# Optimization experiments

Measured on AMD Instinct MI355X. Metric: run time of the kernel, lower is better.

The kernel has to match this reference:

```python
"""Hybrid diffusion / flow-matching backbone step: parallel head groups per layer
(GQA attention with qk-RMSNorm and 2-D axial rotary | short gated conv | multi-scale
pooling), each branch SiLU-gated (Mamba-block style), one combined input projection,
one output projection, adaLN shift/scale/gate modulation, context as an un-noised prefix.

Inputs:
  x_prompt (BATCH, SEQ, D_MODEL)            context tokens of new requests (group i)
  x_sample (DEC_BATCH, DEC_SEQ, D_MODEL)    noisy latent grid tokens (group ii)
  cache_k  (DEC_BATCH, DEPTH, PAST_LEN, N_KV_HEADS, HEAD_DIM)  cached context keys (qk-normed, no rotary)
  cache_v  (DEC_BATCH, DEPTH, PAST_LEN, N_KV_HEADS, HEAD_DIM)  cached context values
  c        (DEC_BATCH, D_MODEL)             conditioning vector of latent requests
  c_ctx    (D_MODEL,)                       learned constant conditioning of context tokens
  weights (stacked over DEPTH)
Output tuple:
  (y_prompt (BATCH, SEQ, D_MODEL),
   y_sample (DEC_BATCH, DEC_SEQ, D_MODEL),
   new_k    (BATCH, DEPTH, SEQ, N_KV_HEADS, HEAD_DIM),
   new_v    (BATCH, DEPTH, SEQ, N_KV_HEADS, HEAD_DIM))
"""
import jax, jax.numpy as jnp
from jax import lax
import numpy as np

D_MODEL = 1024
BATCH = 16
SEQ = 256
DEPTH = 2
DEC_BATCH = 4
DEC_SEQ = 2048
PAST_LEN = 256

GRID_W = 64
N_HEADS = 8
N_KV_HEADS = 2
HEAD_DIM = D_MODEL // 16
ATTN_W = N_HEADS * HEAD_DIM
KV_W = N_KV_HEADS * HEAD_DIM
CONV_W = D_MODEL // 4
POOL_W = D_MODEL // 4
POOL_WINDOWS = (2, 4, 8, 16)
POOL_GROUP = POOL_W // len(POOL_WINDOWS)
MIX_W = ATTN_W + CONV_W + POOL_W
SPLIT_SIZES = (ATTN_W, KV_W, KV_W, ATTN_W, CONV_W, CONV_W, CONV_W, CONV_W, POOL_W, POOL_W)
IN_W = sum(SPLIT_SIZES)
SPLIT_IDX = [int(i) for i in np.cumsum(SPLIT_SIZES)[:-1]]
CONV_K = 3
ROPE_THETA = 10000.0
Q_BLOCK = 128
EPS = 1e-6


def _rmsnorm(x, g):
    xf = x.astype(jnp.float32)
    y = xf * lax.rsqrt(jnp.mean(xf * xf, axis=-1, keepdims=True) + EPS)
    return (y * g.astype(jnp.float32)).astype(x.dtype)


def _rope_angles(n):
    rows = n // GRID_W
    row = jnp.repeat(jnp.arange(rows), GRID_W).astype(jnp.float32)
    col = jnp.tile(jnp.arange(GRID_W), rows).astype(jnp.float32)
    half = HEAD_DIM // 2
    inv = 1.0 / (ROPE_THETA ** (jnp.arange(0, half, 2, dtype=jnp.float32) / half))
    return row[:, None] * inv, col[:, None] * inv


def _rot(x, ang):
    xf = x.astype(jnp.float32)
    x1, x2 = jnp.split(xf, 2, axis=-1)
    cs = jnp.cos(ang)[None, :, None, :]
    sn = jnp.sin(ang)[None, :, None, :]
    return jnp.concatenate([x1 * cs - x2 * sn, x2 * cs + x1 * sn], axis=-1).astype(x.dtype)


def _apply_rope(x, angs):
    half = HEAD_DIM // 2
    return jnp.concatenate([_rot(x[..., :half], angs[0]), _rot(x[..., half:], angs[1])], axis=-1)


def _attend(q, k, v):
    B, S, H, D = q.shape
    KV = k.shape[2]
    G = H // KV
    nb = S // Q_BLOCK
    qb = q.reshape(B, nb, Q_BLOCK, KV, G, D).transpose(1, 0, 2, 3, 4, 5)
    scale = HEAD_DIM ** -0.5

    def one(qblk):
        s = jnp.einsum('bqkgd,btkd->bkgqt', qblk, k).astype(jnp.float32) * scale
        p = jax.nn.softmax(s, axis=-1)
        return jnp.einsum('bkgqt,btkd->bqkgd', p.astype(v.dtype), v)

    o = lax.map(one, qb)
    return o.transpose(1, 0, 2, 3, 4, 5).reshape(B, S, H * D)


def _short_conv(x, w, b):
    n = x.shape[1]
    xp = jnp.pad(x, ((0, 0), (1, 1), (0, 0)))
    return xp[:, 0:n] * w[0] + xp[:, 1:n + 1] * w[1] + xp[:, 2:n + 2] * w[2] + b


def _pool_mix(u, w_pool, scale):
    n = u.shape[1]
    uf = u.astype(jnp.float32)
    cs = jnp.concatenate([jnp.zeros_like(uf[:, :1]), jnp.cumsum(uf, axis=1)], axis=1)
    t = jnp.arange(n)
    outs = []
    for gi, win in enumerate(POOL_WINDOWS):
        sl = slice(gi * POOL_GROUP, (gi + 1) * POOL_GROUP)
        lo = jnp.clip(t - win // 2, 0, n - 1)
        hi = jnp.clip(t - win // 2 + win - 1, 0, n - 1)
        cnt = (hi - lo + 1).astype(jnp.float32)
        d = (cs[:, hi + 1, sl] - cs[:, lo, sl]) / cnt[None, :, None] - uf[:, :, sl]
        outs.append(jnp.einsum('bnc,cd->bnd', d.astype(u.dtype), w_pool[gi]))
    return jnp.concatenate(outs, axis=-1) * scale


def _layer(x, mod, norm_g, w_in, q_g, k_g, conv_w, conv_b, pool_w, pool_scale, w_out,
           angs, ctx_k, ctx_v):
    B, n, _ = x.shape
    shift, scl, gate = jnp.split(mod, 3, axis=-1)
    xn = _rmsnorm(x, norm_g) * (1 + scl) + shift
    proj = xn @ w_in
    q, k, v, z_a, h_c, b_c, c_c, z_c, u_p, z_p = jnp.split(proj, SPLIT_IDX, axis=-1)
    q = _rmsnorm(q.reshape(B, n, N_HEADS, HEAD_DIM), q_g)
    k = _rmsnorm(k.reshape(B, n, N_KV_HEADS, HEAD_DIM), k_g)
    v = v.reshape(B, n, N_KV_HEADS, HEAD_DIM)
    if angs is None:
        k_all, v_all = k, v
    else:
        q = _apply_rope(q, angs)
        k_all = jnp.concatenate([_apply_rope(k, angs), ctx_k], axis=1)
        v_all = jnp.concatenate([v, ctx_v], axis=1)
    attn = _attend(q, k_all, v_all) * jax.nn.silu(z_a)
    conv = b_c * _short_conv(c_c * h_c, conv_w, conv_b) * jax.nn.silu(z_c)
    pool = _pool_mix(u_p, pool_w, pool_scale) * jax.nn.silu(z_p)
    out = jnp.concatenate([attn, conv, pool], axis=-1) @ w_out
    return x + gate * out, k, v


def setup_inputs(seed: int = 0) -> dict:
    key = jax.random.key(seed)
    ks = jax.random.split(key, 20)
    f32 = jnp.float32
    nrm = lambda k, shape, s: jax.random.normal(k, shape, f32) * s
    return {
        "x_prompt": nrm(ks[0], (BATCH, SEQ, D_MODEL), 1.0),
        "x_sample": nrm(ks[1], (DEC_BATCH, DEC_SEQ, D_MODEL), 1.0),
        "cache_k": nrm(ks[2], (DEC_BATCH, DEPTH, PAST_LEN, N_KV_HEADS, HEAD_DIM), 1.0),
        "cache_v": nrm(ks[3], (DEC_BATCH, DEPTH, PAST_LEN, N_KV_HEADS, HEAD_DIM), 1.0),
        "c": nrm(ks[4], (DEC_BATCH, D_MODEL), 1.0),
        "c_ctx": nrm(ks[5], (D_MODEL,), 1.0),
        "norm_g": 1.0 + nrm(ks[6], (DEPTH, D_MODEL), 0.05),
        "w_ada": nrm(ks[7], (DEPTH, D_MODEL, 3 * D_MODEL), 0.5 * D_MODEL ** -0.5),
        "b_ada": nrm(ks[8], (DEPTH, 3 * D_MODEL), 0.02),
        "w_in": nrm(ks[9], (DEPTH, D_MODEL, IN_W), D_MODEL ** -0.5),
        "q_norm_g": 1.0 + nrm(ks[10], (DEPTH, HEAD_DIM), 0.05),
        "k_norm_g": 1.0 + nrm(ks[11], (DEPTH, HEAD_DIM), 0.05),
        "conv_w": nrm(ks[12], (DEPTH, CONV_K, CONV_W), CONV_K ** -0.5),
        "conv_b": nrm(ks[13], (DEPTH, CONV_W), 0.02),
        "pool_w": nrm(ks[14], (DEPTH, len(POOL_WINDOWS), POOL_GROUP, POOL_GROUP), POOL_GROUP ** -0.5),
        "pool_scale": 1.0 + nrm(ks[15], (DEPTH, POOL_W), 0.1),
        "w_out": nrm(ks[16], (DEPTH, MIX_W, D_MODEL), MIX_W ** -0.5),
        "final_g": 1.0 + nrm(ks[17], (D_MODEL,), 0.05),
    }


def reference(x_prompt, x_sample, cache_k, cache_v, c, c_ctx, norm_g, w_ada, b_ada, w_in,
              q_norm_g, k_norm_g, conv_w, conv_b, pool_w, pool_scale, w_out, final_g):
    h = x_prompt
    new_ks, new_vs = [], []
    for l in range(DEPTH):
        mod = (jax.nn.silu(c_ctx) @ w_ada[l] + b_ada[l])[None, None, :]
        h, k_l, v_l = _layer(h, mod, norm_g[l], w_in[l], q_norm_g[l], k_norm_g[l], conv_w[l],
                             conv_b[l], pool_w[l], pool_scale[l], w_out[l], None, None, None)
        new_ks.append(k_l)
        new_vs.append(v_l)
    y_prompt = _rmsnorm(h, final_g)
    new_k = jnp.stack(new_ks, axis=1)
    new_v = jnp.stack(new_vs, axis=1)

    angs = _rope_angles(x_sample.shape[1])
    z = x_sample
    for l in range(DEPTH):
        mod = (jax.nn.silu(c) @ w_ada[l] + b_ada[l])[:, None, :]
        z, _, _ = _layer(z, mod, norm_g[l], w_in[l], q_norm_g[l], k_norm_g[l], conv_w[l],
                         conv_b[l], pool_w[l], pool_scale[l], w_out[l], angs,
                         cache_k[:, l], cache_v[:, l])
    y_sample = _rmsnorm(z, final_g)
    return (y_prompt, y_sample, new_k, new_v)
```

## Files before the change

kernel.hip:

```cpp
#include <hip/hip_runtime.h>
#include <hip/hip_cooperative_groups.h>
#include <cstdint>
#include <cstdio>
namespace cg = cooperative_groups;

#define LAS __attribute__((address_space(3)))
typedef unsigned short bf16_t;
typedef short bf16x8 __attribute__((ext_vector_type(8)));
typedef short s16x4 __attribute__((ext_vector_type(4)));
typedef float f32x4 __attribute__((ext_vector_type(4)));
typedef float f32x16 __attribute__((ext_vector_type(16)));
typedef unsigned u32x4 __attribute__((ext_vector_type(4)));
typedef unsigned u32x2 __attribute__((ext_vector_type(2)));

constexpr int NTOK = 12288, NCTX = 4096, DM = 1024, INW = 2816;
constexpr size_t OUT_NK = 12582912, OUT_NV = 13631488;
constexpr float EPSF = 1e-6f;
constexpr float QSCALE = 0.125f * 1.4426950408889634f;

struct Params {
    const float *x_prompt, *x_sample, *cache_k, *cache_v, *c, *c_ctx, *norm_g, *w_ada, *b_ada, *w_in, *q_g, *k_g, *conv_w, *conv_b,
        *pool_w, *pool_scale, *w_out, *final_g;
    float* out;
    unsigned* bar;
// ... 10 lines not shown
    bf16_t* mix;
    int use_cg;
    int pad;
};

__device__ __forceinline__ unsigned pk_bf16(float lo, float hi) {
    unsigned r;
    asm("v_cvt_pk_bf16_f32 %0, %1, %2" : "=v"(r) : "v"(lo), "v"(hi));
    return r;
}
__device__ __forceinline__ float bf_lo(unsigned u) { return __uint_as_float(u << 16); }
__device__ __forceinline__ float bf_hi(unsigned u) { return __uint_as_float(u & 0xffff0000u); }
__device__ __forceinline__ float silu_f(float z) { return z / (1.0f + __expf(-z)); }
__device__ __forceinline__ f32x4 bf4_to_f32(const u32x2 u) { return (f32x4){bf_lo(u.x), bf_hi(u.x), bf_lo(u.y), bf_hi(u.y)}; }
__device__ __forceinline__ float max3_f(float a, float b, float c) { float r; asm("v_max3_f32 %0, %1, %2, %3" : "=v"(r) : "v"(a), "v"(b), "v"(c)); return r; }
__device__ __forceinline__ int otid() { int t = threadIdx.x; asm volatile("" : "+v"(t)); return t; }

#define XB_TMO 128
#define XB_XCNT(j) (256 + 64 * (j))
#define XB_XSUB(j) (1280 + 64 * (j))
#define XB_XGEN(j) (2304 + 64 * (j))
#define XB_TOP 3328
#define XB_TOPGEN 3392
#define XCD_BAR_WORDS 3456
#define XB_SPIN_CAP (1u << 20)

__device__ __forceinline__ unsigned xb_ld(unsigned* p) { return __hip_atomic_load(p, __ATOMIC_RELAXED, __HIP_MEMORY_SCOPE_AGENT); }
__device__ __forceinline__ unsigned xb_add(unsigned* p, unsigned v) { return __hip_atomic_fetch_add(p, v, __ATOMIC_RELAXED, __HIP_MEMORY_SCOPE_AGENT); }
__device__ __forceinline__ unsigned xb_xcc_id() { return (unsigned)__builtin_amdgcn_s_getreg((3 << 11) | 20) & 0xFu; }
#define XB_SPIN(cond, bar)                                                   \
    do {                                                                     \
        unsigned _sp = 0;                                                    \
        while (cond) {                                                       \
            __builtin_amdgcn_s_sleep(1);                                     \
            if ((++_sp & 255u) == 0u) {                                      \
                if (xb_ld(&(bar)[XB_TMO])) break;                            \
                if (_sp > XB_SPIN_CAP) { atomicAdd(&(bar)[XB_TMO], 1u); break; } \
            }                                                                \
        }                                                                    \
    } while (0)

struct XcdBarrier {
    unsigned* bar;
    unsigned x;
    volatile LAS unsigned* st;
};

__device__ __forceinline__ XcdBarrier xcd_barrier_post(unsigned* bar, volatile LAS unsigned* st) {
    XcdBarrier b;
    b.bar = bar;
    b.x = xb_xcc_id();
    b.st = st;
    if (threadIdx.x == 0) (void)xb_add(&bar[XB_XCNT(b.x)], 1u);
    return b;
}
__device__ __forceinline__ void xcd_barrier_complete(unsigned* bar, unsigned x, unsigned& nloc, unsigned& nx) {
    const unsigned G = gridDim.x * gridDim.y * gridDim.z;
    unsigned sum, cnt, mine, sp = 0u;
    for (;;) {
        sum = 0u; cnt = 0u; mine = 0u;
#pragma unroll
        for (unsigned j = 0; j < 16; ++j) {
            const unsigned c = xb_ld(&bar[XB_XCNT(j)]);
            sum += c; cnt += (c > 0u) ? 1u : 0u; mine = (j == x) ? c : mine;
        }
        if (sum == G) break;
        __builtin_amdgcn_s_sleep(1);
        if ((++sp & 255u) == 0u) {
            if (xb_ld(&bar[XB_TMO])) break;
            if (sp > XB_SPIN_CAP) { atomicAdd(&bar[XB_TMO], 1u); break; }
        }
    }
    nloc = mine > 0u ? mine : 1u;
    nx = cnt > 0u ? cnt : 1u;
}
__device__ __forceinline__ void xcd_barrier(const XcdBarrier& b) {
    asm volatile("s_waitcnt vmcnt(0)" ::: "memory");
    __syncthreads();
    if (threadIdx.x == 0) {
        unsigned* bar = b.bar;
        __builtin_amdgcn_s_waitcnt(0);
        unsigned nloc = b.st[0], nx = b.st[1];
        if (nloc == 0u) { xcd_barrier_complete(bar, b.x, nloc, nx); b.st[0] = nloc; b.st[1] = nx; }
        const unsigned old = xb_add(&bar[XB_XSUB(b.x)], 1u);
        const unsigned gen = old / nloc;
        if (old + 1u == (gen + 1u) * nloc) {
            __builtin_amdgcn_fence(__ATOMIC_RELEASE, "agent");
            asm volatile("s_waitcnt vmcnt(0)" ::: "memory");
            const unsigned og = xb_add(&bar[XB_TOP], 1u);
            const unsigned tg = og / nx;
            if (og + 1u == (tg + 1u) * nx) xb_add(&bar[XB_TOPGEN], 1u);
            else XB_SPIN(xb_ld(&bar[XB_TOPGEN]) == tg, bar);
            __builtin_amdgcn_fence(__ATOMIC_ACQUIRE, "agent");
            xb_add(&bar[XB_XGEN(b.x)], 1u);
            asm volatile("s_waitcnt vmcnt(0)" ::: "memory");
        } else {
            XB_SPIN(xb_ld(&bar[XB_XGEN(b.x)]) == gen, bar);
            __builtin_amdgcn_fence(__ATOMIC_ACQUIRE, "agent");
            asm volatile("s_waitcnt vmcnt(0)" ::: "memory");
        }
    }
    __syncthreads();
}

__device__ __forceinline__ void prep_mod_item(const Params& p, int item, unsigned char* smem) {
    const int tid = otid();
    float* sc = (float*)smem;
    float* red = (float*)(smem + 20480);
    const int l = item / 96, j0 = (item % 96) * 32;
    for (int idx = tid; idx < 5120; idx += 256) {
        const int v = idx >> 10, k = idx & 1023;
        const float cv = (v == 0) ? p.c_ctx[k] : p.c[(v - 1) * 1024 + k];
        sc[idx] = cv / (1.0f + expf(-cv));
    }
    __syncthreads();
    const int cgp = tid & 7, kg = tid >> 3;
    float acc[5][4];
#pragma unroll
    for (int v = 0; v < 5; ++v)
#pragma unroll
        for (int e = 0; e < 4; ++e) acc[v][e] = 0.f;
    const float* wp = p.w_ada + (size_t)l * 1024 * 3072 + j0 + cgp * 4;
    f32x4 wreg[32];
#pragma unroll
    for (int kk = 0; kk < 32; ++kk) wreg[kk] = *(const f32x4*)(wp + (size_t)(kk * 32 + kg) * 3072);
#pragma unroll
    for (int kk = 0; kk < 32; ++kk) {
        const int k = kk * 32 + kg;
        const f32x4 w = wreg[kk];
#pragma unroll
        for (int v = 0; v < 5; ++v) {
            const float s = sc[v * 1024 + k];
#pragma unroll
            for (int e = 0; e < 4; ++e) acc[v][e] += s * w[e];
        }
    }
#pragma unroll
    for (int v = 0; v < 5; ++v)
#pragma unroll
        for (int e = 0; e < 4; ++e) red[kg * 160 + v * 32 + cgp * 4 + e] = acc[v][e];
    __syncthreads();
    if (tid < 160) {
        float s = 0.f;
        for (int g = 0; g < 32; ++g) s += red[g * 160 + tid];
        const int v = tid >> 5, cc = tid & 31;
        p.modv[(size_t)(l * 5 + v) * 3072 + j0 + cc] = s + p.b_ada[l * 3072 + j0 + cc];
    }
    __syncthreads();
}

__device__ __forceinline__ void prep_transpose_item(const float* src, bf16_t* dst, int N, int k0, int n0) {
    const int n = n0 + otid();
    const float* sp = src + (size_t)k0 * N + n;
    float v[64];
#pragma unroll
    for (int i = 0; i < 64; ++i) v[i] = sp[(size_t)i * N];
    bf16_t* d = dst + (size_t)n * 1024 + k0;
#pragma unroll
    for (int c = 0; c < 8; ++c) {
        u32x4 w;
        w.x = pk_bf16(v[c * 8 + 0], v[c * 8 + 1]);
        w.y = pk_bf16(v[c * 8 + 2], v[c * 8 + 3]);
        w.z = pk_bf16(v[c * 8 + 4], v[c * 8 + 5]);
        w.w = pk_bf16(v[c * 8 + 6], v[c * 8 + 7]);
        *(u32x4*)(d + c * 8) = w;
    }
}

__device__ __forceinline__ void phase_prep(const Params& p, unsigned char* smem) {
    for (int it = (int)gridDim.x - 1 - (int)blockIdx.x; it < 192; it += gridDim.x) prep_mod_item(p, it, smem);
    const int NTI = 2 * 11 * 16, NTO = 2 * 4 * 16;
    for (int it = blockIdx.x; it < NTI + NTO; it += gridDim.x) {
        if (it < NTI) {
            const int l = it / 176, r = it % 176, kt = r / 11, nt = r % 11;
            prep_transpose_item(p.w_in + (size_t)l * 1024 * INW, p.WinT + (size_t)l * INW * 1024, INW, kt * 64, nt * 256);
        } else {
            const int t = it - NTI, l = t / 64, r = t % 64, kt = r / 4, nt = r % 4;
            prep_transpose_item(p.w_out + (size_t)l * 1024 * 1024, p.WoutT + (size_t)l * 1024 * 1024, 1024, kt * 64, nt * 256);
        }
    }
    const int gsz = gridDim.x * 256;
    for (int i = blockIdx.x * 256 + otid(); i < 131072; i += gsz) {
        const int which = i >> 16, j4 = (i & 65535) * 4;
        const int d = j4 & 63, t = (j4 >> 6) & 255, kvh = (j4 >> 14) & 1, bl = j4 >> 15;
        const size_t si = ((size_t)(bl * 256 + t) * 2 + kvh) * 64 + d;
        const f32x4 v = *(const f32x4*)((which ? p.cache_v : p.cache_k) + si);
        u32x2 w;
        w.x = pk_bf16(v[0], v[1]);
        w.y = pk_bf16(v[2], v[3]);
        *(u32x2*)((which ? p.vc : p.kc) + j4) = w;
    }
    for (int j = blockIdx.x * 256 + otid(); j < 32768; j += gsz) {
        const int cc = j & 63, d = (j >> 6) & 63, lg = j >> 12;
        const float v = p.pool_w[((size_t)lg * 64 + cc) * 64 + d];
        p.PoolT[j] = (bf16_t)(pk_bf16(v, 0.f) & 0xffffu);
    }
    for (int j = blockIdx.x * 256 + otid(); j < 1024; j += gsz) {
        const int a = j & 15, r = j >> 4;
        const float inv = 1.0f / powf(10000.0f, (float)(2 * a) / 32.0f);
        const float ang = (float)r * inv;
        const float kf = rintf(ang * 0.15915494309189535f);
        float rr = fmaf(-kf, 6.2831854820251465f, ang);
        rr = fmaf(-kf, -1.7484555e-7f, rr);
        p.rope[j] = cosf(rr);
        p.rope[1024 + j] = sinf(rr);
    }
}

__device__ __forceinline__ float wave_sum(float v) {
#pragma unroll
    for (int o = 32; o >= 1; o >>= 1) v += __shfl_xor(v, o);
    return v;
}

__device__ __forceinline__ void phase_xn(const Params& p, int layer) {
    const int tid = otid(), lane = tid & 63, wave = tid >> 6;
    const int nw = gridDim.x * 4, w = blockIdx.x * 4 + wave;
    for (int t0 = w * 6; t0 < NTOK; t0 += nw * 6) {
        f32x4 x[6][4];
        if (layer == 0) {
#pragma unroll
            for (int u = 0; u < 6; ++u) {
                const int tok = t0 + u;
                const float* src = tok < NCTX ? p.x_prompt + (size_t)tok * DM : p.x_sample + (size_t)(tok - NCTX) * DM;
#pragma unroll
                for (int i = 0; i < 4; ++i) x[u][i] = *(const f32x4*)(src + i * 256 + lane * 4);
            }
        } else {
            u32x2 r[6][4];
#pragma unroll
            for (int u = 0; u < 6; ++u)
#pragma unroll
                for (int i = 0; i < 4; ++i) r[u][i] = *(const u32x2*)(p.h + (size_t)(t0 + u) * DM + i * 256 + lane * 4);
#pragma unroll
            for (int u = 0; u < 6; ++u)
#pragma unroll
                for (int i = 0; i < 4; ++i) x[u][i] = bf4_to_f32(r[u][i]);
        }
#pragma unroll
        for (int u = 0; u < 6; ++u) {
            const int tok = t0 + u;
            const int v = tok < NCTX ? 0 : 1 + ((tok - NCTX) >> 11);
            const float* mv = p.modv + (size_t)(layer * 5 + v) * 3072;
            float ss = 0.f;
#pragma unroll
            for (int i = 0; i < 4; ++i) ss += x[u][i][0] * x[u][i][0] + x[u][i][1] * x[u][i][1] + x[u][i][2] * x[u][i][2] + x[u][i][3] * x[u][i][3];
            ss = wave_sum(ss);
            const float rstd = rsqrtf(ss * (1.0f / 1024.0f) + EPSF);
#pragma unroll
            for (int i = 0; i < 4; ++i) {
                const int k = i * 256 + lane * 4;
                const f32x4 g = *(const f32x4*)(p.norm_g + layer * 1024 + k);
                const f32x4 sh = *(const f32x4*)(mv + k);
                const f32x4 sc = *(const f32x4*)(mv + 1024 + k);
                float o[4];
#pragma unroll
                for (int e = 0; e < 4; ++e) o[e] = x[u][i][e] * rstd * g[e] * (1.0f + sc[e]) + sh[e];
                u32x2 wv;
                wv.x = pk_bf16(o[0], o[1]);
                wv.y = pk_bf16(o[2], o[3]);
                *(u32x2*)(p.xn + (size_t)tok * DM + k) = wv;
            }
        }
    }
}

__device__ __forceinline__ void phase_final(const Params& p) {
    const int tid = otid(), lane = tid & 63, wave = tid >> 6;
    const int nw = gridDim.x * 4, w = blockIdx.x * 4 + wave;
    f32x4 g[4];
#pragma unroll
    for (int i = 0; i < 4; ++i) g[i] = *(const f32x4*)(p.final_g + i * 256 + lane * 4);
    for (int t0 = w * 6; t0 < NTOK; t0 += nw * 6) {
        f32x4 x[6][4];
#pragma unroll
        for (int u = 0; u < 6; ++u)
#pragma unroll
            for (int i = 0; i < 4; ++i) x[u][i] = *(const f32x4*)(p.out + (size_t)(t0 + u) * DM + i * 256 + lane * 4);
#pragma unroll
        for (int u = 0; u < 6; ++u) {
            float* row = p.out + (size_t)(t0 + u) * DM;
            float ss = 0.f;
#pragma unroll
            for (int i = 0; i < 4; ++i) ss += x[u][i][0] * x[u][i][0] + x[u][i][1] * x[u][i][1] + x[u][i][2] * x[u][i][2] + x[u][i][3] * x[u][i][3];
            ss = wave_sum(ss);
            const float rstd = rsqrtf(ss * (1.0f / 1024.0f) + EPSF);
#pragma unroll
            for (int i = 0; i < 4; ++i) *(f32x4*)(row + i * 256 + lane * 4) = x[u][i] * rstd * g[i];
        }
    }
}

template <int MODE, int MI, int STG = 0>
__device__ __forceinline__ void gemm_epilogue(const Params& p, int layer, int mw, int nw, f32x4 (&acc)[MI][4], int fr, int fq,
                                              unsigned char* ct = nullptr, int m0t = 0, int n0t = 0) {
    if (MODE == 0) {
        const bool ctx = mw < NCTX;
        if (nw < 640) {
            const bool isq = nw < 512;
            const float* gp = (isq ? p.q_g : p.k_g) + layer * 64;
            f32x4 gv[4];
#pragma unroll
            for (int ni = 0; ni < 4; ++ni) gv[ni] = *(const f32x4*)(gp + ni * 16 + fq * 4);
#pragma unroll
            for (int mi = 0; mi < MI; ++mi) {
                const int tok = mw + mi * 16 + fr;
                float ss = 0.f;
#pragma unroll
                for (int ni = 0; ni < 4; ++ni)
#pragma unroll
                    for (int e = 0; e < 4; ++e) ss += acc[mi][ni][e] * acc[mi][ni][e];
                ss += __shfl_xor(ss, 16);
                ss += __shfl_xor(ss, 32);
                const float rstd = rsqrtf(ss * (1.0f / 64.0f) + EPSF);
                f32x4 val[4];
#pragma unroll
                for (int ni = 0; ni < 4; ++ni) val[ni] = acc[mi][ni] * rstd * gv[ni];
                if (!isq && ctx) {
                    float* nk = p.out + OUT_NK + ((size_t)((tok >> 8) * 2 + layer) * 256 + (tok & 255)) * 128 + (nw - 512) + fq * 4;
#pragma unroll
                    for (int ni = 0; ni < 4; ++ni) *(f32x4*)(nk + ni * 16) = val[ni];
                }
                if (!ctx) {
                    const int pos = (tok - NCTX) & 2047, prow = pos >> 6, pcol = pos & 63;
                    const f32x4 cr = *(const f32x4*)(p.rope + prow * 16 + fq * 4), sr = *(const f32x4*)(p.rope + 1024 + prow * 16 + fq * 4);
                    const f32x4 cc = *(const f32x4*)(p.rope + pcol * 16 + fq * 4), sn = *(const f32x4*)(p.rope + 1024 + pcol * 16 + fq * 4);
                    const f32x4 a0 = val[0], a1 = val[1], a2 = val[2], a3 = val[3];
                    val[0] = a0 * cr - a1 * sr;
                    val[1] = a1 * cr + a0 * sr;
                    val[2] = a2 * cc - a3 * sn;
                    val[3] = a3 * cc + a2 * sn;
                }
                if (isq) {
#pragma unroll
                    for (int ni = 0; ni < 4; ++ni) val[ni] = val[ni] * QSCALE;
                }
                bf16_t* pr = p.proj + (size_t)tok * INW + nw + fq * 4;
#pragma unroll
                for (int ni = 0; ni < 4; ++ni) {
                    u32x2 w;
                    w.x = pk_bf16(val[ni][0], val[ni][1]);
                    w.y = pk_bf16(val[ni][2], val[ni][3]);
                    if (STG) *(u32x2*)(ct + (tok - m0t) * 272 + (nw - n0t + fq * 4 + ni * 16) * 2) = w;
                    else *(u32x2*)(pr + ni * 16) = w;
                }
            }
        } else {
            const bool isv = nw < 768;
#pragma unroll
            for (int mi = 0; mi < MI; ++mi) {
                const int tok = mw + mi * 16 + fr;
                bf16_t* pr = p.proj + (size_t)tok * INW + nw + fq * 4;
#pragma unroll
                for (int ni = 0; ni < 4; ++ni) {
                    u32x2 w;
                    w.x = pk_bf16(acc[mi][ni][0], acc[mi][ni][1]);
                    w.y = pk_bf16(acc[mi][ni][2], acc[mi][ni][3]);
                    if (STG) *(u32x2*)(ct + (tok - m0t) * 272 + (nw - n0t + fq * 4 + ni * 16) * 2) = w;
                    else *(u32x2*)(pr + ni * 16) = w;
                }
                if (isv && ctx) {
                    float* nv = p.out + OUT_NV + ((size_t)((tok >> 8) * 2 + layer) * 256 + (tok & 255)) * 128 + (nw - 640) + fq * 4;
#pragma unroll
                    for (int ni = 0; ni < 4; ++ni) *(f32x4*)(nv + ni * 16) = acc[mi][ni];
                }
            }
        }
    } else {
        const int v = mw < NCTX ? 0 : 1 + ((mw - NCTX) >> 11);
        const float* gate = p.modv + (size_t)(layer * 5 + v) * 3072 + 2048 + nw + fq * 4;
        f32x4 gt[4];
#pragma unroll
        for (int ni = 0; ni < 4; ++ni) gt[ni] = *(const f32x4*)(gate + ni * 16);
#pragma unroll
        for (int mi = 0; mi < MI; ++mi) {
            const int tok = mw + mi * 16 + fr;
            const size_t eo = (size_t)tok * DM + nw + fq * 4;
            const float* xin = (tok < NCTX ? p.x_prompt + (size_t)tok * DM : p.x_sample + (size_t)(tok - NCTX) * DM) + nw + fq * 4;
#pragma unroll
            for (int ni = 0; ni < 4; ++ni) {
                if (layer == 0) {
                    const f32x4 r = *(const f32x4*)(xin + ni * 16) + gt[ni] * acc[mi][ni];
                    u32x2 w;
                    w.x = pk_bf16(r[0], r[1]);
                    w.y = pk_bf16(r[2], r[3]);
                    *(u32x2*)(p.h + eo + ni * 16) = w;
                } else {
                    const f32x4 o = bf4_to_f32(*(const u32x2*)(p.h + eo + ni * 16));
                    *(f32x4*)(p.out + eo + ni * 16) = o + gt[ni] * acc[mi][ni];
                }
            }
        }
    }
}

template <int MODE>
__device__ __forceinline__ void gemm_tile(const Params& p, int layer, int mt, int nt, unsigned char* smem) {
    const int tid = otid(), lane = tid & 63, wave = tid >> 6, wm = wave >> 1, wn = wave & 1;
    const int fr = lane & 15, fq = lane >> 4;
    const int m0 = mt * 128, n0 = nt * 128;
    const bf16_t* A = (MODE == 0 ? p.xn : p.mix) + (size_t)m0 * 1024;
    const bf16_t* B = (MODE == 0 ? p.WinT + (size_t)layer * INW * 1024 : p.WoutT + (size_t)layer * 1024 * 1024) + (size_t)n0 * 1024;
    f32x4 acc[4][4];
#pragma unroll
    for (int i = 0; i < 4; ++i)
#pragma unroll
        for (int j = 0; j < 4; ++j) acc[i][j] = (f32x4){0.f, 0.f, 0.f, 0.f};

    const int srow = tid >> 3, scc = tid & 7;
    const bf16_t* ag = A + (size_t)srow * 1024 + scc * 8;
    const bf16_t* bg = B + (size_t)srow * 1024 + scc * 8;
    const int wofs = srow * 128 + ((scc ^ (srow & 7)) * 16);
    u32x4 raA[4], rbA[4], raB[4], rbB[4];
    auto gload = [&](int kt, u32x4* ra, u32x4* rb) {
#pragma unroll
        for (int i = 0; i < 4; ++i) {
            ra[i] = *(const u32x4*)(ag + (size_t)i * 32 * 1024 + kt * 64);
            rb[i] = *(const u32x4*)(bg + (size_t)i * 32 * 1024 + kt * 64);
        }
    };
    auto swrite = [&](int buf, const u32x4* ra, const u32x4* rb) {
        unsigned char* Aw = smem + buf * 32768;
#pragma unroll
        for (int i = 0; i < 4; ++i) {
            *(u32x4*)(Aw + wofs + i * 4096) = ra[i];
            *(u32x4*)(Aw + 16384 + wofs + i * 4096) = rb[i];
        }
    };
    gload(0, raA, rbA);
    gload(1, raB, rbB);
    swrite(0, raA, rbA);
    __syncthreads();
    const int aro = (wm * 64 + fr) * 128, bro = (wn * 64 + fr) * 128, sw = fr & 7;
    auto step = [&](int kt, u32x4* la, u32x4* lb, const u32x4* wa, const u32x4* wb) {
        const unsigned char* As = smem + (kt & 1) * 32768;
        const unsigned char* Bs = As + 16384;
        bf16x8 af[2][4], bf[2][4];
#pragma unroll
        for (int kk = 0; kk < 2; ++kk) {
            const int co = ((kk * 4 + fq) ^ sw) * 16;
#pragma unroll
            for (int i = 0; i < 4; ++i) {
                af[kk][i] = *(const bf16x8*)(As + aro + i * 2048 + co);
                bf[kk][i] = *(const bf16x8*)(Bs + bro + i * 2048 + co);
            }
        }
        if (kt + 2 < 16) gload(kt + 2, la, lb);
        __builtin_amdgcn_sched_barrier(0);
#pragma unroll
        for (int mi = 0; mi < 4; ++mi)
#pragma unroll
            for (int ni = 0; ni < 4; ++ni) acc[mi][ni] = __builtin_amdgcn_mfma_f32_16x16x32_bf16(bf[0][ni], af[0][mi], acc[mi][ni], 0, 0, 0);
        __builtin_amdgcn_sched_barrier(0);
        if (kt + 1 < 16) swrite((kt + 1) & 1, wa, wb);
        __builtin_amdgcn_sched_barrier(0);
#pragma unroll
        for (int mi = 0; mi < 4; ++mi)
#pragma unroll
            for (int ni = 0; ni < 4; ++ni) acc[mi][ni] = __builtin_amdgcn_mfma_f32_16x16x32_bf16(bf[1][ni], af[1][mi], acc[mi][ni], 0, 0, 0);
        __syncthreads();
    };
    for (int kt = 0; kt < 16; kt += 2) {
        step(kt, raA, rbA, raB, rbB);
        step(kt + 1, raB, rbB, raA, rbA);
    }

    gemm_epilogue<MODE, 4>(p, layer, m0 + wm * 64, n0 + wn * 64, acc, fr, fq);
}

template <int MODE>
__device__ __forceinline__ void gemm_tile256(const Params& p, int layer, int mt, int nt, unsigned char* smem) {
    const int tid = otid(), lane = tid & 63, wave = tid >> 6, wm = wave >> 1, wn = wave & 1;
    const int fr = lane & 15, fq = lane >> 4;
    const int m0 = mt * 256, n0 = nt * 128;
    const bf16_t* A = (MODE == 0 ? p.xn : p.mix) + (size_t)m0 * 1024;
    const bf16_t* B = (MODE == 0 ? p.WinT + (size_t)layer * INW * 1024 : p.WoutT + (size_t)layer * 1024 * 1024) + (size_t)n0 * 1024;
    f32x4 acc[8][4];
#pragma unroll
    for (int i = 0; i < 8; ++i)
#pragma unroll
        for (int j = 0; j < 4; ++j) acc[i][j] = (f32x4){0.f, 0.f, 0.f, 0.f};
    const int srow = tid >> 2, scc = tid & 3;
    const bf16_t* ag = A + (size_t)srow * 1024 + scc * 8;
    const bf16_t* bg = B + (size_t)srow * 1024 + scc * 8;
    const int wofs = srow * 64 + ((scc ^ ((4 - ((srow >> 2) & 3)) & 3)) * 16);
    u32x4 raA[4], rbA[2], raB[4], rbB[2];
    auto gload = [&](int kt, u32x4* ra, u32x4* rb) {
#pragma unroll
        for (int i = 0; i < 4; ++i) ra[i] = *(const u32x4*)(ag + (size_t)i * 64 * 1024 + kt * 32);
#pragma unroll
        for (int i = 0; i < 2; ++i) rb[i] = *(const u32x4*)(bg + (size_t)i * 64 * 1024 + kt * 32);
    };
    auto swrite = [&](int buf, const u32x4* ra, const u32x4* rb) {
        unsigned char* Aw = smem + buf * 24576;
#pragma unroll
        for (int i = 0; i < 4; ++i) *(u32x4*)(Aw + wofs + i * 4096) = ra[i];
#pragma unroll
        for (int i = 0; i < 2; ++i) *(u32x4*)(Aw + 16384 + wofs + i * 4096) = rb[i];
    };
    gload(0, raA, rbA);
    gload(1, raB, rbB);
    swrite(0, raA, rbA);
    __syncthreads();
    const int co = (fq ^ ((4 - ((fr >> 2) & 3)) & 3)) * 16;
    const int aro = (wm * 128 + fr) * 64 + co, bro = (wn * 64 + fr) * 64 + co;
    auto step = [&](int kt, u32x4* la, u32x4* lb, const u32x4* wa, const u32x4* wb) {
        const unsigned char* As = smem + (kt & 1) * 24576;
        const unsigned char* Bs = As + 16384;
        bf16x8 af[8], bf[4];
#pragma unroll
        for (int i = 0; i < 4; ++i) bf[i] = *(const bf16x8*)(Bs + bro + i * 1024);
#pragma unroll
        for (int i = 0; i < 8; ++i) af[i] = *(const bf16x8*)(As + aro + i * 1024);
        if (kt + 2 < 32) gload(kt + 2, la, lb);
        __builtin_amdgcn_sched_barrier(0);
#pragma unroll
        for (int mi = 0; mi < 4; ++mi)
#pragma unroll
            for (int ni = 0; ni < 4; ++ni) acc[mi][ni] = __builtin_amdgcn_mfma_f32_16x16x32_bf16(bf[ni], af[mi], acc[mi][ni], 0, 0, 0);
        __builtin_amdgcn_sched_barrier(0);
        if (kt + 1 < 32) swrite((kt + 1) & 1, wa, wb);
        __builtin_amdgcn_sched_barrier(0);
#pragma unroll
        for (int mi = 4; mi < 8; ++mi)
#pragma unroll
            for (int ni = 0; ni < 4; ++ni) acc[mi][ni] = __builtin_amdgcn_mfma_f32_16x16x32_bf16(bf[ni], af[mi], acc[mi][ni], 0, 0, 0);
        __syncthreads();
    };
    for (int kt = 0; kt < 32; kt += 2) {
        step(kt, raA, rbA, raB, rbB);
        step(kt + 1, raB, rbB, raA, rbA);
    }
    gemm_epilogue<MODE, 8>(p, layer, m0 + wm * 128, n0 + wn * 64, acc, fr, fq);
}

template <int MODE>
__device__ __forceinline__ void gemm_tile256_dma(const Params& p, int layer, int mt, int nt, unsigned char* smem) {
    const int tid = otid(), lane = tid & 63, wave = tid >> 6, wm = wave >> 1, wn = wave & 1;
    const int fr = lane & 15, fq = lane >> 4;
    const int m0 = mt * 256, n0 = nt * 128;
    const bf16_t* A = (MODE == 0 ? p.xn : p.mix) + (size_t)m0 * 1024;
    const bf16_t* B = (MODE == 0 ? p.WinT + (size_t)layer * INW * 1024 : p.WoutT + (size_t)layer * 1024 * 1024) + (size_t)n0 * 1024;
    f32x4 acc[8][4];
#pragma unroll
    for (int i = 0; i < 8; ++i)
#pragma unroll
        for (int j = 0; j < 4; ++j) acc[i][j] = (f32x4){0.f, 0.f, 0.f, 0.f};
    const int lrow = lane >> 2, lc = (lane & 3) ^ ((4 - ((lane >> 4) & 3)) & 3);
    const bf16_t* agp = A + (size_t)(wave * 64 + lrow) * 1024 + lc * 8;
    const bf16_t* bgp = B + (size_t)(wave * 32 + lrow) * 1024 + lc * 8;
    LAS unsigned char* lbase = (LAS unsigned char*)smem;
    const int la_off = wave * 4096 + lane * 16, lb_off = 16384 + wave * 2048 + lane * 16;
    auto dma = [&](int kt, int stage) {
        LAS unsigned char* sb = lbase + stage * 24576;
#pragma unroll
        for (int i = 0; i < 4; ++i)
            __builtin_amdgcn_global_load_lds((const void*)(agp + (size_t)i * 16 * 1024 + kt * 32), (LAS void*)(sb + la_off + i * 1024), 16, 0, 0);
#pragma unroll
        for (int i = 0; i < 2; ++i)
            __builtin_amdgcn_global_load_lds((const void*)(bgp + (size_t)i * 16 * 1024 + kt * 32), (LAS void*)(sb + lb_off + i * 1024), 16, 0, 0);
    };
    dma(0, 0);
    dma(1, 1);
    asm volatile("s_waitcnt vmcnt(6)" ::: "memory");
    __builtin_amdgcn_s_barrier();
    const int co = (fq ^ ((4 - ((fr >> 2) & 3)) & 3)) * 16;
    const int aro = (wm * 128 + fr) * 64 + co, bro = 16384 + (wn * 64 + fr) * 64 + co;
    int st = 0, st2 = 2;
    const unsigned lds0 = (unsigned)(uintptr_t)lbase;
#pragma unroll 1
    for (int kt = 0; kt < 32; ++kt) {
        const unsigned sa = lds0 + st * 24576 + aro, sbb = lds0 + st * 24576 + bro;
        bf16x8 af[8], bf[4];
#define FRAG_RD(dst, addr, OFF) asm volatile("ds_read_b128 %0, %1 offset:" #OFF : "=&v"(dst) : "v"(addr))
        FRAG_RD(bf[0], sbb, 0); FRAG_RD(bf[1], sbb, 1024); FRAG_RD(bf[2], sbb, 2048); FRAG_RD(bf[3], sbb, 3072);
        FRAG_RD(af[0], sa, 0); FRAG_RD(af[1], sa, 1024); FRAG_RD(af[2], sa, 2048); FRAG_RD(af[3], sa, 3072);
        FRAG_RD(af[4], sa, 4096); FRAG_RD(af[5], sa, 5120); FRAG_RD(af[6], sa, 6144); FRAG_RD(af[7], sa, 7168);
#undef FRAG_RD
        __builtin_amdgcn_sched_barrier(0);
        if (kt + 2 < 32) dma(kt + 2, st2);
        __builtin_amdgcn_sched_barrier(0);
        asm volatile("s_waitcnt lgkmcnt(4)" ::: "memory");
        __builtin_amdgcn_sched_barrier(0);
#pragma unroll
        for (int mi = 0; mi < 4; ++mi)
#pragma unroll
            for (int ni = 0; ni < 4; ++ni) acc[mi][ni] = __builtin_amdgcn_mfma_f32_16x16x32_bf16(bf[ni], af[mi], acc[mi][ni], 0, 0, 0);
        __builtin_amdgcn_sched_barrier(0);
        asm volatile("s_waitcnt lgkmcnt(0)" ::: "memory");
        __builtin_amdgcn_sched_barrier(0);
#pragma unroll
        for (int mi = 4; mi < 8; ++mi)
#pragma unroll
            for (int ni = 0; ni < 4; ++ni) acc[mi][ni] = __builtin_amdgcn_mfma_f32_16x16x32_bf16(bf[ni], af[mi], acc[mi][ni], 0, 0, 0);
        __builtin_amdgcn_sched_barrier(0);
        if (kt + 2 < 32) asm volatile("s_waitcnt vmcnt(6)" ::: "memory");
        else asm volatile("s_waitcnt vmcnt(0)" ::: "memory");
        __builtin_amdgcn_s_barrier();
        st = st == 2 ? 0 : st + 1;
        st2 = st2 == 2 ? 0 : st2 + 1;
    }
    if (MODE == 0) {
        gemm_epilogue<0, 8, 1>(p, layer, m0 + wm * 128, n0 + wn * 64, acc, fr, fq, smem, m0, n0);
        __syncthreads();
        u32x4 cv[16];
#pragma unroll
        for (int i = 0; i < 16; ++i) { const int e = tid + 256 * i; cv[i] = *(const u32x4*)(smem + (e >> 4) * 272 + (e & 15) * 16); }
#pragma unroll
        for (int i = 0; i < 16; ++i) { const int e = tid + 256 * i; *(u32x4*)(p.proj + (size_t)(m0 + (e >> 4)) * INW + n0 + (e & 15) * 8) = cv[i]; }
        __syncthreads();
    } else {
#pragma unroll 1
        for (int pass = 0; pass < 2; ++pass) {
            if (wm == pass) {
#pragma unroll
                for (int mi = 0; mi < 8; ++mi)
#pragma unroll
                    for (int ni = 0; ni < 4; ++ni) *(f32x4*)(smem + (mi * 16 + fr) * 528 + (wn * 64 + ni * 16 + fq * 4) * 4) = acc[mi][ni];
            }
            __syncthreads();
            const int rbase = m0 + pass * 128;
            const int c4 = (tid & 31) * 4;
            f32x4 ho[16];
#pragma unroll
            for (int i = 0; i < 16; ++i) {
                const int tok = rbase + (tid >> 5) + 8 * i;
                if (layer == 0) ho[i] = *(const f32x4*)((tok < NCTX ? p.x_prompt + (size_t)tok * DM : p.x_sample + (size_t)(tok - NCTX) * DM) + n0 + c4);
                else ho[i] = bf4_to_f32(*(const u32x2*)(p.h + (size_t)tok * DM + n0 + c4));
            }
            const int v = rbase < NCTX ? 0 : 1 + ((rbase - NCTX) >> 11);
            const f32x4 gt = *(const f32x4*)(p.modv + (size_t)(layer * 5 + v) * 3072 + 2048 + n0 + c4);
#pragma unroll
            for (int i = 0; i < 16; ++i) {
                const int row = (tid >> 5) + 8 * i, tok = rbase + row;
                const f32x4 a = *(const f32x4*)(smem + row * 528 + c4 * 4);
                const f32x4 r = ho[i] + gt * a;
                if (layer == 0) {
                    u32x2 w;
                    w.x = pk_bf16(r[0], r[1]);
                    w.y = pk_bf16(r[2], r[3]);
                    *(u32x2*)(p.h + (size_t)tok * DM + n0 + c4) = w;
                } else {
                    *(f32x4*)(p.out + (size_t)tok * DM + n0 + c4) = r;
                }
            }
            __syncthreads();
        }
    }
}

__device__ __forceinline__ void gemm_piece64_dma(const Params& p, int layer, int m0, int n0, unsigned char* smem) {
    const int tid = otid(), lane = tid & 63, wave = tid >> 6, wm = wave >> 1, wn = wave & 1;
    const int fr = lane & 15, fq = lane >> 4;
    const bf16_t* A = p.xn + (size_t)m0 * 1024;
    const bf16_t* B = p.WinT + (size_t)layer * INW * 1024 + (size_t)n0 * 1024;
    f32x4 acc[2][4];
#pragma unroll
    for (int i = 0; i < 2; ++i)
#pragma unroll
        for (int j = 0; j < 4; ++j) acc[i][j] = (f32x4){0.f, 0.f, 0.f, 0.f};
    const int lrow = lane >> 2, lc = (lane & 3) ^ ((4 - ((lane >> 4) & 3)) & 3);
    const bf16_t* agp = A + (size_t)(wave * 16 + lrow) * 1024 + lc * 8;
    const bf16_t* bgp = B + (size_t)(wave * 32 + lrow) * 1024 + lc * 8;
    LAS unsigned char* lbase = (LAS unsigned char*)smem;
    const int la_off = wave * 1024 + lane * 16, lb_off = 4096 + wave * 2048 + lane * 16;
    auto dma = [&](int kt, int stage) {
        LAS unsigned char* sb = lbase + stage * 12288;
        __builtin_amdgcn_global_load_lds((const void*)(agp + kt * 32), (LAS void*)(sb + la_off), 16, 0, 0);
#pragma unroll
        for (int i = 0; i < 2; ++i)
            __builtin_amdgcn_global_load_lds((const void*)(bgp + (size_t)i * 16 * 1024 + kt * 32), (LAS void*)(sb + lb_off + i * 1024), 16, 0, 0);
    };
    dma(0, 0);
    dma(1, 1);
    asm volatile("s_waitcnt vmcnt(3)" ::: "memory");
    __builtin_amdgcn_s_barrier();
    const int co = (fq ^ ((4 - ((fr >> 2) & 3)) & 3)) * 16;
    const int aro = (wm * 32 + fr) * 64 + co, bro = 4096 + (wn * 64 + fr) * 64 + co;
    int st = 0, st2 = 2;
    const unsigned lds0 = (unsigned)(uintptr_t)lbase;
#pragma unroll 1
    for (int kt = 0; kt < 32; ++kt) {
        const unsigned sa = lds0 + st * 12288 + aro, sbb = lds0 + st * 12288 + bro;
        bf16x8 af[2], bf[4];
#define FRAG_RD(dst, addr, OFF) asm volatile("ds_read_b128 %0, %1 offset:" #OFF : "=&v"(dst) : "v"(addr))
        FRAG_RD(bf[0], sbb, 0); FRAG_RD(bf[1], sbb, 1024); FRAG_RD(bf[2], sbb, 2048); FRAG_RD(bf[3], sbb, 3072);
        FRAG_RD(af[0], sa, 0); FRAG_RD(af[1], sa, 1024);
#undef FRAG_RD
        __builtin_amdgcn_sched_barrier(0);
        if (kt + 2 < 32) dma(kt + 2, st2);
        __builtin_amdgcn_sched_barrier(0);
        asm volatile("s_waitcnt lgkmcnt(0)" ::: "memory");
        __builtin_amdgcn_sched_barrier(0);
#pragma unroll
        for (int mi = 0; mi < 2; ++mi)
#pragma unroll
            for (int ni = 0; ni < 4; ++ni) acc[mi][ni] = __builtin_amdgcn_mfma_f32_16x16x32_bf16(bf[ni], af[mi], acc[mi][ni], 0, 0, 0);
        __builtin_amdgcn_sched_barrier(0);
        if (kt + 2 < 32) asm volatile("s_waitcnt vmcnt(3)" ::: "memory");
        else asm volatile("s_waitcnt vmcnt(0)" ::: "memory");
        __builtin_amdgcn_s_barrier();
        st = st == 2 ? 0 : st + 1;
        st2 = st2 == 2 ? 0 : st2 + 1;
    }
    gemm_epilogue<0, 2, 1>(p, layer, m0 + wm * 32, n0 + wn * 64, acc, fr, fq, smem, m0, n0);
    __syncthreads();
    u32x4 cv[4];
#pragma unroll
    for (int i = 0; i < 4; ++i) { const int e = tid + 256 * i; cv[i] = *(const u32x4*)(smem + (e >> 4) * 272 + (e & 15) * 16); }
#pragma unroll
    for (int i = 0; i < 4; ++i) { const int e = tid + 256 * i; *(u32x4*)(p.proj + (size_t)(m0 + (e >> 4)) * INW + n0 + (e & 15) * 8) = cv[i]; }
    __syncthreads();
}

template <int MODE>
__device__ __forceinline__ void phase_gemm(const Params& p, int layer, unsigned char* smem) {
    const int NT = MODE == 0 ? 22 : 8;
    const int total = 96 * NT;
    if (gridDim.x == 512) {
        const int xcd = blockIdx.x & 7, slot = blockIdx.x >> 3;
        if (MODE == 0) {
            for (int idx = slot; idx < 128; idx += 64) gemm_tile256_dma<MODE>(p, layer, xcd * 6 + idx % 6, idx / 6, smem);
            if (slot < 16) gemm_piece64_dma(p, layer, (xcd * 6 + 2 + (slot >> 2)) * 256 + (slot & 3) * 64, 21 * 128, smem);
        } else {
            if (slot < 32) gemm_tile256_dma<MODE>(p, layer, xcd * 6 + slot % 6, slot / 6, smem);
            else {
                const int d = 32 + ((slot - 32) >> 1);
                gemm_tile<MODE>(p, layer, (xcd * 6 + d % 6) * 2 + (slot & 1), d / 6, smem);
            }
        }
    } else {
        for (int t = blockIdx.x; t < total; t += gridDim.x) gemm_tile<MODE>(p, layer, t / NT, t % NT, smem);
    }
}

template <int VAR>
__device__ __forceinline__ void attn_unit(const Params& p, int layer, int unit, unsigned char* smem) {
    const int tid = otid(), lane = tid & 63, wave = tid >> 6;
    const int r31 = lane & 31, hh = lane >> 5;
    int b, head, qblk, tokbase, nself, ntiles;
    if (unit < 512) { b = unit >> 7; head = (unit >> 4) & 7; qblk = unit & 15; tokbase = NCTX + b * 2048; nself = 2048; ntiles = 36; }
    else { const int u = unit - 512; b = u >> 4; head = (u >> 1) & 7; qblk = u & 1; tokbase = b * 256; nself = 256; ntiles = 4; }
    const int kvh = head >> 2;
    const int qtok = tokbase + qblk * 128 + wave * 32 + r31;
    bf16x8 qf[4];
    {
        const bf16_t* qp = p.proj + (size_t)qtok * INW + head * 64 + hh * 8;
#pragma unroll
        for (int ks = 0; ks < 4; ++ks) qf[ks] = *(const bf16x8*)(qp + ks * 16);
    }
    const bf16_t* kself = p.proj + (size_t)tokbase * INW + 512 + kvh * 64;
    const bf16_t* vself = p.proj + (size_t)tokbase * INW + 640 + kvh * 64;
    const bf16_t* kcache = p.kc + (size_t)((b * 2 + layer) * 2 + kvh) * 256 * 64;
    const bf16_t* vcache = p.vc + (size_t)((b * 2 + layer) * 2 + kvh) * 256 * 64;
    const int srow = tid >> 3, scc = tid & 7;
    const int kwo = srow * 128 + ((scc ^ ((srow >> 1) & 7)) * 16);
    const int vwo = srow * 128 + ((scc ^ (((srow >> 1) & 1) << 2)) * 16);
    u32x4 rkA[2], rvA[2], rkB[2], rvB[2];
    auto gload = [&](int j, u32x4* rk, u32x4* rv) {
        const int key0 = j * 64;
#pragma unroll
        for (int i = 0; i < 2; ++i) {
            const int row = srow + 32 * i;
            if (key0 < nself) {
                rk[i] = *(const u32x4*)(kself + (size_t)(key0 + row) * INW + scc * 8);
                rv[i] = *(const u32x4*)(vself + (size_t)(key0 + row) * INW + scc * 8);
            } else {
                rk[i] = *(const u32x4*)(kcache + (size_t)(key0 - nself + row) * 64 + scc * 8);
                rv[i] = *(const u32x4*)(vcache + (size_t)(key0 - nself + row) * 64 + scc * 8);
            }
        }
    };
    auto swrite = [&](int buf, const u32x4* rk, const u32x4* rv) {
        unsigned char* kb = smem + buf * 16384;
        unsigned char* vb = kb + 8192;
#pragma unroll
        for (int i = 0; i < 2; ++i) {
            *(u32x4*)(kb + kwo + i * 32 * 128) = rk[i];
            *(u32x4*)(vb + vwo + i * 32 * 128) = rv[i];
        }
    };
    f32x16 o[2];
#pragma unroll
    for (int i = 0; i < 16; ++i) { o[0][i] = 0.f; o[1][i] = 0.f; }
    float mrun = 0.f, mmax = -1e30f, lrun = 0.f;
    f32x16 negm, zero16;
#pragma unroll
    for (int i = 0; i < 16; ++i) { negm[i] = 0.f; zero16[i] = 0.f; }
    bool shifted = false;
    gload(0, rkA, rvA);
    swrite(0, rkA, rvA);
    if (ntiles > 1) gload(1, rkB, rvB);
    __syncthreads();
    const int kro = r31 * 128, ksw = (r31 >> 1) & 7;
    const int vq = 4 * hh + ((lane & 15) >> 2);
    const int vsw = ((vq >> 1) & 1) << 2;
    const int vcl = ((lane >> 4) & 1) * 2 + ((lane & 3) >> 1);
    const int vro0 = vq * 128 + (((0 * 4 + vcl) ^ vsw) * 16) + (lane & 1) * 8;
    const int vro1 = vq * 128 + (((1 * 4 + vcl) ^ vsw) * 16) + (lane & 1) * 8;
    auto step = [&](int j, u32x4* lk, u32x4* lv, const u32x4* wk, const u32x4* wv) {
        const unsigned char* kb = smem + (j & 1) * 16384;
        const unsigned char* vb = kb + 8192;
        bf16x8 kf[2][4];
#pragma unroll
        for (int sb = 0; sb < 2; ++sb)
#pragma unroll
            for (int ks = 0; ks < 4; ++ks) kf[sb][ks] = *(const bf16x8*)(kb + sb * 4096 + kro + (((ks * 2 + hh) ^ ksw) * 16));
        bf16x8 vf[2][2][2];
#pragma unroll
        for (int sb = 0; sb < 2; ++sb)
#pragma unroll
            for (int s2 = 0; s2 < 2; ++s2)
#pragma unroll
                for (int dt = 0; dt < 2; ++dt) {
                    const LAS unsigned char* va = (const LAS unsigned char*)(vb) + (sb * 32 + s2 * 16) * 128 + (dt ? vro1 : vro0);
                    const s16x4 a0 = __builtin_amdgcn_ds_read_tr16_b64_v4i16((LAS s16x4*)(va));
                    const s16x4 a1 = __builtin_amdgcn_ds_read_tr16_b64_v4i16((LAS s16x4*)(va + 8 * 128));
                    vf[sb][s2][dt] = (bf16x8){a0[0], a0[1], a0[2], a0[3], a1[0], a1[1], a1[2], a1[3]};
                }
        if (VAR != 1 && j + 2 < ntiles) gload(j + 2, lk, lv);
        __builtin_amdgcn_sched_barrier(0);
        f32x16 s[2];
        float mloc, lsum = 0.f;
        bf16x8 pf[2][2];
#pragma unroll
        for (int sb = 0; sb < 2; ++sb)
#pragma unroll
            for (int ks = 0; ks < 4; ++ks) {
                if (ks == 0) {
                    if (shifted) s[sb] = __builtin_amdgcn_mfma_f32_32x32x16_bf16(kf[sb][ks], qf[ks], negm, 0, 0, 0);
                    else s[sb] = __builtin_amdgcn_mfma_f32_32x32x16_bf16(kf[sb][ks], qf[ks], zero16, 0, 0, 0);
                } else s[sb] = __builtin_amdgcn_mfma_f32_32x32x16_bf16(kf[sb][ks], qf[ks], s[sb], 0, 0, 0);
            }
#pragma unroll
        for (int sb = 0; sb < 2; ++sb) {
            float m0 = max3_f(s[sb][0], s[sb][1], s[sb][2]);
#pragma unroll
            for (int i = 3; i < 15; i += 2) m0 = max3_f(m0, s[sb][i], s[sb][i + 1]);
            m0 = fmaxf(m0, s[sb][15]);
            mloc = sb == 0 ? m0 : fmaxf(mloc, m0);
#pragma unroll
            for (int i = 0; i < 16; ++i) { if (VAR != 2) { s[sb][i] = __builtin_amdgcn_exp2f(s[sb][i]); lsum += s[sb][i]; } }
#pragma unroll
            for (int s2 = 0; s2 < 2; ++s2) {
                u32x4 pw;
                pw.x = pk_bf16(s[sb][s2 * 8 + 0], s[sb][s2 * 8 + 1]);
                pw.y = pk_bf16(s[sb][s2 * 8 + 2], s[sb][s2 * 8 + 3]);
                pw.z = pk_bf16(s[sb][s2 * 8 + 4], s[sb][s2 * 8 + 5]);
                pw.w = pk_bf16(s[sb][s2 * 8 + 6], s[sb][s2 * 8 + 7]);
                pf[sb][s2] = __builtin_bit_cast(bf16x8, pw);
            }
#pragma unroll
            for (int s2 = 0; s2 < 2; ++s2)
#pragma unroll
                for (int dt = 0; dt < 2; ++dt) o[dt] = __builtin_amdgcn_mfma_f32_32x32x16_bf16(vf[sb][s2][dt], pf[sb][s2], o[dt], 0, 0, 0);
        }
        lrun += lsum;
        __builtin_amdgcn_sched_barrier(0);
        mloc = fmaxf(mloc, __shfl_xor(mloc, 32));
        mmax = fmaxf(mmax, mrun + mloc);
        if (__builtin_expect(__any(fabsf(mmax - mrun) > 40.0f), 0)) {
            asm volatile("" ::: "memory");
            const float alpha = __builtin_amdgcn_exp2f(mrun - mmax);
            mrun = mmax;
            lrun *= alpha;
            shifted = true;
#pragma unroll
            for (int i = 0; i < 16; ++i) { o[0][i] *= alpha; o[1][i] *= alpha; negm[i] = -mrun; }
        }
        if (VAR != 1 && j + 1 < ntiles) swrite((j + 1) & 1, wk, wv);
        __syncthreads();
    };
    for (int j = 0; j < ntiles; j += 2) {
        step(j, rkA, rvA, rkB, rvB);
        step(j + 1, rkB, rvB, rkA, rvA);
    }
// ... 276 lines not shown
```

Measured before the change: 564.2 us.

## Split prep blocks between transpose and mod work; stage final residual in bf16

Weight-transpose items are halved to 32-row k-slices and given to a dedicated 5/8 of the blocks, while the remaining blocks compute the adaLN modulation vectors concurrently rather than every block doing both. The last layer's residual output is written as bf16 into the xn scratch buffer instead of fp32 into out, and the final RMSNorm reads that bf16. This halves the intermediate write and read traffic but adds one extra bf16 rounding before the final norm. The 64-row piece GEMM is also issued before the 256 tiles to shorten the tail.

Result: faster. 550.1 us (-2.5%).

```diff
diff --git a/kernel.hip b/kernel.hip
--- a/kernel.hip
+++ b/kernel.hip
@@ -186,12 +186,12 @@
 __device__ __forceinline__ void prep_transpose_item(const float* src, bf16_t* dst, int N, int k0, int n0) {
     const int n = n0 + otid();
     const float* sp = src + (size_t)k0 * N + n;
-    float v[64];
-#pragma unroll
-    for (int i = 0; i < 64; ++i) v[i] = sp[(size_t)i * N];
+    float v[32];
+#pragma unroll
+    for (int i = 0; i < 32; ++i) v[i] = sp[(size_t)i * N];
     bf16_t* d = dst + (size_t)n * 1024 + k0;
 #pragma unroll
-    for (int c = 0; c < 8; ++c) {
+    for (int c = 0; c < 4; ++c) {
         u32x4 w;
         w.x = pk_bf16(v[c * 8 + 0], v[c * 8 + 1]);
         w.y = pk_bf16(v[c * 8 + 2], v[c * 8 + 3]);
@@ -202,16 +202,20 @@
 }
 
 __device__ __forceinline__ void phase_prep(const Params& p, unsigned char* smem) {
-    for (int it = (int)gridDim.x - 1 - (int)blockIdx.x; it < 192; it += gridDim.x) prep_mod_item(p, it, smem);
-    const int NTI = 2 * 11 * 16, NTO = 2 * 4 * 16;
-    for (int it = blockIdx.x; it < NTI + NTO; it += gridDim.x) {
-        if (it < NTI) {
-            const int l = it / 176, r = it % 176, kt = r / 11, nt = r % 11;
-            prep_transpose_item(p.w_in + (size_t)l * 1024 * INW, p.WinT + (size_t)l * INW * 1024, INW, kt * 64, nt * 256);
-        } else {
-            const int t = it - NTI, l = t / 64, r = t % 64, kt = r / 4, nt = r % 4;
-            prep_transpose_item(p.w_out + (size_t)l * 1024 * 1024, p.WoutT + (size_t)l * 1024 * 1024, 1024, kt * 64, nt * 256);
-        }
+    const int ntb = (int)gridDim.x * 5 / 8, nmb = (int)gridDim.x - ntb;
+    const int NTI = 2 * 11 * 32, NTO = 2 * 4 * 32;
+    if ((int)blockIdx.x < ntb) {
+        for (int it = blockIdx.x; it < NTI + NTO; it += ntb) {
+            if (it < NTI) {
+                const int l = it / 352, r = it % 352, kt = r / 11, nt = r % 11;
+                prep_transpose_item(p.w_in + (size_t)l * 1024 * INW, p.WinT + (size_t)l * INW * 1024, INW, kt * 32, nt * 256);
+            } else {
+                const int t = it - NTI, l = t / 128, r = t % 128, kt = r / 4, nt = r % 4;
+                prep_transpose_item(p.w_out + (size_t)l * 1024 * 1024, p.WoutT + (size_t)l * 1024 * 1024, 1024, kt * 32, nt * 256);
+            }
+        }
+    } else {
+        for (int it = (int)blockIdx.x - ntb; it < 192; it += nmb) prep_mod_item(p, it, smem);
     }
     const int gsz = gridDim.x * 256;
     for (int i = blockIdx.x * 256 + otid(); i < 131072; i += gsz) {
@@ -306,21 +310,25 @@
 #pragma unroll
     for (int i = 0; i < 4; ++i) g[i] = *(const f32x4*)(p.final_g + i * 256 + lane * 4);
     for (int t0 = w * 6; t0 < NTOK; t0 += nw * 6) {
-        f32x4 x[6][4];
+        u32x2 r[6][4];
 #pragma unroll
         for (int u = 0; u < 6; ++u)
 #pragma unroll
-            for (int i = 0; i < 4; ++i) x[u][i] = *(const f32x4*)(p.out + (size_t)(t0 + u) * DM + i * 256 + lane * 4);
+            for (int i = 0; i < 4; ++i) r[u][i] = *(const u32x2*)(p.xn + (size_t)(t0 + u) * DM + i * 256 + lane * 4);
 #pragma unroll
         for (int u = 0; u < 6; ++u) {
             float* row = p.out + (size_t)(t0 + u) * DM;
+            f32x4 x[4];
             float ss = 0.f;
 #pragma unroll
-            for (int i = 0; i < 4; ++i) ss += x[u][i][0] * x[u][i][0] + x[u][i][1] * x[u][i][1] + x[u][i][2] * x[u][i][2] + x[u][i][3] * x[u][i][3];
+            for (int i = 0; i < 4; ++i) {
+                x[i] = bf4_to_f32(r[u][i]);
+                ss += x[i][0] * x[i][0] + x[i][1] * x[i][1] + x[i][2] * x[i][2] + x[i][3] * x[i][3];
+            }
             ss = wave_sum(ss);
             const float rstd = rsqrtf(ss * (1.0f / 1024.0f) + EPSF);
 #pragma unroll
-            for (int i = 0; i < 4; ++i) *(f32x4*)(row + i * 256 + lane * 4) = x[u][i] * rstd * g[i];
+            for (int i = 0; i < 4; ++i) *(f32x4*)(row + i * 256 + lane * 4) = x[i] * rstd * g[i];
         }
     }
 }
@@ -420,8 +428,11 @@
                     w.y = pk_bf16(r[2], r[3]);
                     *(u32x2*)(p.h + eo + ni * 16) = w;
                 } else {
-                    const f32x4 o = bf4_to_f32(*(const u32x2*)(p.h + eo + ni * 16));
-                    *(f32x4*)(p.out + eo + ni * 16) = o + gt[ni] * acc[mi][ni];
+                    const f32x4 r = bf4_to_f32(*(const u32x2*)(p.h + eo + ni * 16)) + gt[ni] * acc[mi][ni];
+                    u32x2 w;
+                    w.x = pk_bf16(r[0], r[1]);
+                    w.y = pk_bf16(r[2], r[3]);
+                    *(u32x2*)(p.xn + eo + ni * 16) = w;
                 }
             }
         }
@@ -675,7 +686,10 @@
                     w.y = pk_bf16(r[2], r[3]);
                     *(u32x2*)(p.h + (size_t)tok * DM + n0 + c4) = w;
                 } else {
-                    *(f32x4*)(p.out + (size_t)tok * DM + n0 + c4) = r;
+                    u32x2 w;
+                    w.x = pk_bf16(r[0], r[1]);
+                    w.y = pk_bf16(r[2], r[3]);
+                    *(u32x2*)(p.xn + (size_t)tok * DM + n0 + c4) = w;
                 }
             }
             __syncthreads();
@@ -754,8 +768,8 @@
     if (gridDim.x == 512) {
         const int xcd = blockIdx.x & 7, slot = blockIdx.x >> 3;
         if (MODE == 0) {
+            if (slot < 16) gemm_piece64_dma(p, layer, (xcd * 6 + 2 + (slot >> 2)) * 256 + (slot & 3) * 64, 21 * 128, smem);
             for (int idx = slot; idx < 128; idx += 64) gemm_tile256_dma<MODE>(p, layer, xcd * 6 + idx % 6, idx / 6, smem);
-            if (slot < 16) gemm_piece64_dma(p, layer, (xcd * 6 + 2 + (slot >> 2)) * 256 + (slot & 3) * 64, 21 * 128, smem);
         } else {
             if (slot < 32) gemm_tile256_dma<MODE>(p, layer, xcd * 6 + slot % 6, slot / 6, smem);
             else {
```
